# Kernel tuning notes

Measured on AMD Instinct MI355X. Metric: run time of the kernel, lower is better.

## Reference

```python
"""Two-layer hybrid decoder trunk with parallel gated token mixers.

Each layer: x += W_o( sum_b sigmoid(gate_b(h)) * P_b(mixer_b(h)) ), h = RMSNorm(x), then x += SwiGLU(RMSNorm(x)).
Mixers (all causal, all fed by ONE combined input projection of h):
  A: RWKV-7 time mixing (data-dependent decay, generalised delta-rule matrix state)
  B: multi-scale causal pooling (windows 2/4/8/16, mean minus self, per-group linear, per-channel scale)
  C: short gated convolution  B * conv3(C * u)
  D: sliding-window (128) grouped-query attention with per-head sinks, QK-norm and rotary
Inputs:  x (BATCH, SEQ, D_MODEL) float32, positions (BATCH, SEQ) int32, stacked per-layer weights.
Output:  (BATCH, SEQ, D_MODEL).
"""
import jax, jax.numpy as jnp
from jax import lax

D_MODEL = 1024
BATCH = 16
SEQ = 4096
DEPTH = 2

RW_HEADS = 8
RW_HEAD_DIM = 64
RW_W = RW_HEADS * RW_HEAD_DIM
DECAY_LORA = 64
ICLR_LORA = 64
GATE_LORA = 128
LNX_EPS = 64e-5
RW_COLS = 3 * RW_W + DECAY_LORA + ICLR_LORA + GATE_LORA
POOL_GROUPS = 4
POOL_W = 512
POOL_GW = POOL_W // POOL_GROUPS
POOL_WINDOWS = (2, 4, 8, 16)
POOL_MAXW = 16
CONV_W = 512
CONV_K = 3
ATT_HQ = 8
ATT_HKV = 2
ATT_G = ATT_HQ // ATT_HKV
ATT_HD = 64
ATT_WINDOW = 128
ATT_BLOCK = 128
ROPE_THETA = 10000.0
ATT_COLS = (ATT_HQ + 2 * ATT_HKV) * ATT_HD
N_BRANCH = 4
GATE_COLS = N_BRANCH * D_MODEL
IN_COLS = RW_COLS + POOL_W + 3 * CONV_W + ATT_COLS + GATE_COLS
IN_SPLITS = (RW_COLS, RW_COLS + POOL_W, RW_COLS + POOL_W + 3 * CONV_W, RW_COLS + POOL_W + 3 * CONV_W + ATT_COLS)
D_FF = ((8 * D_MODEL // 3 + 255) // 256) * 256
NORM_EPS = 1e-6


def rms_norm(x, g):
    xf = x.astype(jnp.float32)
    y = xf * lax.rsqrt(jnp.mean(xf * xf, axis=-1, keepdims=True) + NORM_EPS)
    return (y * g.astype(jnp.float32)).astype(x.dtype)


def token_shift(u):
    return jnp.pad(u, ((0, 0), (1, 0), (0, 0)))[:, :-1]


def wkv7_scan(r, decay, k, v, kk, a):
    b, s, h, n = r.shape

    def step(state, inp):
        r_t, w_t, k_t, v_t, kk_t, a_t = inp
        s_kk = jnp.einsum('bhij,bhj->bhi', state, kk_t)
        state = (state * w_t[:, :, None, :]
                 - s_kk[..., None] * (kk_t * a_t)[:, :, None, :]
                 + v_t[..., None] * k_t[:, :, None, :])
        y_t = jnp.einsum('bhij,bhj->bhi', state, r_t)
        return state, y_t

    xs = tuple(jnp.moveaxis(t, 1, 0) for t in (r, decay, k, v, kk, a))
    state0 = jnp.zeros((b, h, n, n), jnp.float32)
    _, ys = lax.scan(step, state0, xs)
    return jnp.moveaxis(ys, 0, 1)


def rwkv7_mixer(p, mu, w_decay_up, w0, a_up, a0, g_up, k_k, k_a, r_k, lnx_g, lnx_b):
    dt = p.dtype
    b, s, _ = p.shape
    p = p.astype(jnp.float32)
    p = p + (token_shift(p) - p) * mu.astype(jnp.float32)
    r, k, v, wd, ad, gd = jnp.split(
        p, [RW_W, 2 * RW_W, 3 * RW_W, 3 * RW_W + DECAY_LORA, 3 * RW_W + DECAY_LORA + ICLR_LORA], axis=-1)
    w = -jax.nn.softplus(-(w0 + jnp.tanh(wd) @ w_decay_up)) - 0.5
    decay = jnp.exp(-jnp.exp(w))
    a = jax.nn.sigmoid(a0 + ad @ a_up)
    g = jax.nn.sigmoid(gd) @ g_up
    heads = lambda t: t.reshape(b, s, RW_HEADS, RW_HEAD_DIM)
    kk = heads(k * k_k)
    kk = kk / jnp.maximum(jnp.sqrt(jnp.sum(kk * kk, axis=-1, keepdims=True)), 1e-12)
    k = k * (1.0 + (a - 1.0) * k_a)
    rh, kh, vh, ah = heads(r), heads(k), heads(v), heads(a)
    y = wkv7_scan(rh, heads(decay), kh, vh, kk, ah)
    mean = jnp.mean(y, axis=-1, keepdims=True)
    var = jnp.mean(jnp.square(y - mean), axis=-1, keepdims=True)
    y = ((y - mean) * lax.rsqrt(var + LNX_EPS)).reshape(b, s, RW_W) * lnx_g + lnx_b
    bonus = jnp.sum(rh * kh * r_k.astype(jnp.float32), axis=-1, keepdims=True) * vh
    y = y + bonus.reshape(b, s, RW_W)
    return (y * g).astype(dt)


def pool_mixer(u, pool_w, pool_scale):
    dt = u.dtype
    b, s, _ = u.shape
    uf = u.astype(jnp.float32)
    cs = jnp.cumsum(uf, axis=1)
    cs_pad = jnp.pad(cs, ((0, 0), (POOL_MAXW, 0), (0, 0)))
    t = jnp.arange(s)
    outs = []
    for gi, win in enumerate(POOL_WINDOWS):
        sl = slice(gi * POOL_GW, (gi + 1) * POOL_GW)
        lag = cs_pad[:, POOL_MAXW - win:POOL_MAXW - win + s, sl]
        count = jnp.minimum(t + 1, win).astype(jnp.float32)[None, :, None]
        outs.append((cs[..., sl] - lag) / count - uf[..., sl])
    z = jnp.stack(outs, axis=2)
    z = jnp.einsum('bsgc,gcd->bsgd', z, pool_w.astype(jnp.float32)).reshape(b, s, POOL_W)
    return (z * pool_scale.astype(jnp.float32)).astype(dt)


def causal_depthwise_conv(u, w):
    c = u.shape[-1]
    return lax.conv_general_dilated(
        u, w[:, None, :].astype(u.dtype), window_strides=(1,), padding=[(CONV_K - 1, 0)],
        dimension_numbers=('NWC', 'WIO', 'NWC'), feature_group_count=c)


def short_conv_mixer(p, conv_w):
    b_gate, c_gate, u = jnp.split(p, [CONV_W, 2 * CONV_W], axis=-1)
    return b_gate * causal_depthwise_conv(c_gate * u, conv_w)


def rope(x, positions):
    half = x.shape[-1] // 2
    inv = ROPE_THETA ** (-jnp.arange(half, dtype=jnp.float32) * 2.0 / x.shape[-1])
    ang = positions.astype(jnp.float32)[..., None] * inv
    cos, sin = jnp.cos(ang)[:, :, None, :], jnp.sin(ang)[:, :, None, :]
    x1, x2 = x[..., :half], x[..., half:]
    return jnp.concatenate([x1 * cos - x2 * sin, x2 * cos + x1 * sin], axis=-1)


def swa_sink_attention(p, positions, q_norm_g, k_norm_g, sinks):
    dt = p.dtype
    b, s, _ = p.shape
    q, k, v = jnp.split(p, [ATT_HQ * ATT_HD, (ATT_HQ + ATT_HKV) * ATT_HD], axis=-1)
    q = rope(rms_norm(q.reshape(b, s, ATT_HQ, ATT_HD), q_norm_g).astype(jnp.float32), positions)
    k = rope(rms_norm(k.reshape(b, s, ATT_HKV, ATT_HD), k_norm_g).astype(jnp.float32), positions)
    v = v.reshape(b, s, ATT_HKV, ATT_HD).astype(jnp.float32)
    nb = s // ATT_BLOCK
    qb = q.reshape(b, nb, ATT_BLOCK, ATT_HKV, ATT_G, ATT_HD)

    def with_prev(t):
        t = t.reshape(b, nb, ATT_BLOCK, ATT_HKV, ATT_HD)
        prev = jnp.pad(t, ((0, 0), (1, 0), (0, 0), (0, 0), (0, 0)))[:, :-1]
        return jnp.concatenate([prev, t], axis=2)

    kc, vc = with_prev(k), with_prev(v)
    scores = jnp.einsum('bnqkgd,bnjkd->bnkgqj', qb, kc) * (ATT_HD ** -0.5)
    qi = jnp.arange(ATT_BLOCK)[:, None] + ATT_BLOCK
    kj = jnp.arange(2 * ATT_BLOCK)[None, :]
    dist = qi - kj
    band = (dist >= 0) & (dist < ATT_WINDOW)
    has_prev = (jnp.arange(nb)[:, None, None] > 0) | (kj >= ATT_BLOCK)[None]
    mask = band[None] & has_prev
    scores = jnp.where(mask[None, :, None, None], scores, -jnp.inf)
    sink = sinks.astype(jnp.float32).reshape(ATT_HKV, ATT_G)[None, None, :, :, None, None]
    m = jnp.maximum(jnp.max(scores, axis=-1, keepdims=True), sink)
    e = jnp.exp(scores - m)
    probs = e / (jnp.sum(e, axis=-1, keepdims=True) + jnp.exp(sink - m))
    o = jnp.einsum('bnkgqj,bnjkd->bnqkgd', probs, vc).reshape(b, s, ATT_HQ * ATT_HD)
    return o.astype(dt)


def setup_inputs(seed: int = 0) -> dict:
    key = jax.random.key(seed)
    ks = jax.random.split(key, 32)
    f32 = jnp.float32
    nrm = lambda i, shape, scale: jax.random.normal(ks[i], shape, f32) * scale
    L = DEPTH
    x = jax.random.normal(ks[0], (BATCH, SEQ, D_MODEL), f32)
    offset = jax.random.randint(ks[1], (BATCH, 1), 0, 1024, dtype=jnp.int32)
    positions = offset + jnp.arange(SEQ, dtype=jnp.int32)[None, :]
    return {
        'x': x,
        'positions': positions,
        'norm1_g': 1.0 + nrm(2, (L, D_MODEL), 0.02),
        'w_in': nrm(3, (L, D_MODEL, IN_COLS), D_MODEL ** -0.5),
        'shift_mu': jax.random.uniform(ks[4], (L, RW_COLS), f32),
        'w_decay_up': nrm(5, (L, DECAY_LORA, RW_W), 0.1 * DECAY_LORA ** -0.5),
        'w0': jax.random.uniform(ks[6], (L, RW_W), f32, -5.0, -0.5),
        'a_up': nrm(7, (L, ICLR_LORA, RW_W), ICLR_LORA ** -0.5),
        'a0': nrm(8, (L, RW_W), 0.1),
        'g_up': nrm(9, (L, GATE_LORA, RW_W), GATE_LORA ** -0.5),
        'k_k': 0.85 + nrm(10, (L, RW_W), 0.05),
        'k_a': 1.0 + nrm(11, (L, RW_W), 0.05),
        'r_k': nrm(12, (L, RW_HEADS, RW_HEAD_DIM), 0.1),
        'lnx_g': 1.0 + nrm(13, (L, RW_W), 0.02),
        'lnx_b': nrm(14, (L, RW_W), 0.02),
        'w_rwkv_out': nrm(15, (L, RW_W, D_MODEL), RW_W ** -0.5),
        'pool_w': nrm(16, (L, POOL_GROUPS, POOL_GW, POOL_GW), POOL_GW ** -0.5),
        'pool_scale': 1.0 + nrm(17, (L, POOL_W), 0.1),
        'w_pool_out': nrm(18, (L, POOL_W, D_MODEL), POOL_W ** -0.5),
        'conv_w': nrm(19, (L, CONV_K, CONV_W), CONV_K ** -0.5),
        'w_conv_out': nrm(20, (L, CONV_W, D_MODEL), CONV_W ** -0.5),
        'q_norm_g': 1.0 + nrm(21, (L, ATT_HD), 0.02),
        'k_norm_g': 1.0 + nrm(22, (L, ATT_HD), 0.02),
        'sinks': nrm(23, (L, ATT_HQ), 1.0),
        'w_attn_out': nrm(24, (L, ATT_HQ * ATT_HD, D_MODEL), (ATT_HQ * ATT_HD) ** -0.5),
        'w_o': nrm(25, (L, D_MODEL, D_MODEL), D_MODEL ** -0.5),
        'norm2_g': 1.0 + nrm(26, (L, D_MODEL), 0.02),
        'w_ffn_gate': nrm(27, (L, D_MODEL, D_FF), D_MODEL ** -0.5),
        'w_ffn_up': nrm(28, (L, D_MODEL, D_FF), D_MODEL ** -0.5),
        'w_ffn_down': nrm(29, (L, D_FF, D_MODEL), D_FF ** -0.5),
    }


def reference(x, positions, norm1_g, w_in, shift_mu, w_decay_up, w0, a_up, a0, g_up, k_k, k_a, r_k,
              lnx_g, lnx_b, w_rwkv_out, pool_w, pool_scale, w_pool_out, conv_w, w_conv_out,
              q_norm_g, k_norm_g, sinks, w_attn_out, w_o, norm2_g, w_ffn_gate, w_ffn_up, w_ffn_down):
    b, s, d = x.shape
    for i in range(DEPTH):
        h = rms_norm(x, norm1_g[i])
        p = h @ w_in[i]
        p_rw, p_pool, p_conv, p_att, p_gate = jnp.split(p, IN_SPLITS, axis=-1)
        y_a = rwkv7_mixer(p_rw, shift_mu[i], w_decay_up[i], w0[i], a_up[i], a0[i], g_up[i],
                          k_k[i], k_a[i], r_k[i], lnx_g[i], lnx_b[i]) @ w_rwkv_out[i]
        y_b = pool_mixer(p_pool, pool_w[i], pool_scale[i]) @ w_pool_out[i]
        y_c = short_conv_mixer(p_conv, conv_w[i]) @ w_conv_out[i]
        y_d = swa_sink_attention(p_att, positions, q_norm_g[i], k_norm_g[i], sinks[i]) @ w_attn_out[i]
        gates = jax.nn.sigmoid(p_gate.astype(jnp.float32)).reshape(b, s, N_BRANCH, d).astype(x.dtype)
        mixed = (gates[:, :, 0] * y_a + gates[:, :, 1] * y_b
                 + gates[:, :, 2] * y_c + gates[:, :, 3] * y_d)
        x = x + mixed @ w_o[i]
        h = rms_norm(x, norm2_g[i])
        x = x + (jax.nn.silu(h @ w_ffn_gate[i]) * (h @ w_ffn_up[i])) @ w_ffn_down[i]
    return x
```

## Files before the change

### kernel.hip

```cpp
#include <hip/hip_runtime.h>
#include <hip/hip_cooperative_groups.h>
#include <cstdio>
#include <cstdint>
namespace cg = cooperative_groups;

#define LAS __attribute__((address_space(3)))
typedef unsigned short bf16_t;
typedef short bf16x8 __attribute__((ext_vector_type(8)));
typedef float f32x4 __attribute__((ext_vector_type(4)));
typedef float f32x2 __attribute__((ext_vector_type(2)));
typedef unsigned u32x4 __attribute__((ext_vector_type(4)));
typedef unsigned u32x2 __attribute__((ext_vector_type(2)));

constexpr int MTOK = 65536, SEQ = 4096, DM = 1024, NL = 2;
constexpr int RWC = 1792, INC = 8704, DFF = 2816;
constexpr int NTHR = 512;
constexpr size_t MiB = 1u << 20;
constexpr size_t OW_IN = 0, OW_LORA = 8912896, OW_BR = OW_LORA + 393216, OW_O = OW_BR + 2097152, OW_GU = OW_O + 1048576, OW_D = OW_GU + 5767168, LW_ELEMS = OW_D + 2883584;
constexpr size_t WS_W = 0, WS_BONUS = 82 * MiB, WS_ROPE = 84 * MiB, WS_H = 92 * MiB, WS_M3 = 220 * MiB, WS_PRW = 412 * MiB, WS_PPOOL = 636 * MiB,
                 WS_PCONV = 700 * MiB, WS_PATT = 892 * MiB, WS_ALORA = 988 * MiB, WS_END = 1020 * MiB;
constexpr size_t WS_LORA = 636 * MiB, WS_YRAW = 828 * MiB, WS_MA = 892 * MiB, WS_GSCR = 956 * MiB, WS_MIXED = 412 * MiB, WS_ACT = 220 * MiB;
static_assert(2 * LW_ELEMS * 2 <= WS_BONUS, "weights fit");
constexpr int LDS_BYTES = 147456;

struct Params { const void* in[30]; float* out; unsigned char* ws; int ph_lo, ph_hi; };

__device__ __forceinline__ unsigned cvt_pk_bf16(float lo, float hi) { unsigned r; asm volatile("v_cvt_pk_bf16_f32 %0, %1, %2" : "=v"(r) : "v"(lo), "v"(hi)); return r; }
__device__ __forceinline__ void unpack8(const u32x4 w, float (&f)[8]) {
    f[0] = __uint_as_float(w.x << 16); f[1] = __uint_as_float(w.x & 0xffff0000u); f[2] = __uint_as_float(w.y << 16); f[3] = __uint_as_float(w.y & 0xffff0000u);
    f[4] = __uint_as_float(w.z << 16); f[5] = __uint_as_float(w.z & 0xffff0000u); f[6] = __uint_as_float(w.w << 16); f[7] = __uint_as_float(w.w & 0xffff0000u);
}
__device__ __forceinline__ u32x4 pack8(const float (&f)[8]) { u32x4 w; w.x = cvt_pk_bf16(f[0], f[1]); w.y = cvt_pk_bf16(f[2], f[3]); w.z = cvt_pk_bf16(f[4], f[5]); w.w = cvt_pk_bf16(f[6], f[7]); return w; }
__device__ __forceinline__ u32x4 ld16(const bf16_t* p) { return *(const u32x4*)p; }
__device__ __forceinline__ void ld8f(const float* p, float (&f)[8]) { const f32x4 a = *(const f32x4*)p, b = *(const f32x4*)(p + 4); f[0] = a.x; f[1] = a.y; f[2] = a.z; f[3] = a.w; f[4] = b.x; f[5] = b.y; f[6] = b.z; f[7] = b.w; }
__device__ __forceinline__ float sigmoidf_(float x) { return 1.0f / (1.0f + __expf(-x)); }
__device__ __forceinline__ const void* karg(int idx) {
    const __attribute__((address_space(4))) unsigned long long* kp = (const __attribute__((address_space(4))) unsigned long long*)__builtin_amdgcn_kernarg_segment_ptr();
    asm volatile("" : "+s"(kp));
    return (const void*)kp[idx];
}
#define KWS ((unsigned char*)karg(31))
#define KOUT ((float*)karg(30))
__device__ __forceinline__ int tid_(int wv) { int t; asm volatile("v_mbcnt_lo_u32_b32 %0, -1, 0\n\tv_mbcnt_hi_u32_b32 %0, -1, %0" : "=v"(t)); return (wv << 6) | t; }
__device__ __forceinline__ int bid_() { int b = blockIdx.x; asm volatile("" : "+s"(b)); return b; }
__device__ __forceinline__ float dpp_sum8(float v) {
    v += __builtin_bit_cast(float, __builtin_amdgcn_mov_dpp(__builtin_bit_cast(int, v), 0xB1, 0xF, 0xF, true));
    v += __builtin_bit_cast(float, __builtin_amdgcn_mov_dpp(__builtin_bit_cast(int, v), 0x4E, 0xF, 0xF, true));
    v += __builtin_bit_cast(float, __builtin_amdgcn_mov_dpp(__builtin_bit_cast(int, v), 0x141, 0xF, 0xF, true));
    return v;
}

namespace pg {
constexpr int BM = 256, BK = 64, HALF = 128, HTB = HALF * BK * 2, NXCD = 8, WGM = 8;
__device__ __forceinline__ int lds_byte(int r, int c) { const int st = (r >> 4) * 2 + (c >> 5), rr = r & 15, cc = c & 31, ob = rr * 64 + cc * 2; return st * 1024 + (ob ^ (((ob >> 9) & 1) << 5)); }
__device__ __forceinline__ void stage_rc(int b, int& R, int& C) { const int st = b / 1024, sb = b % 1024, swz = sb ^ (((sb >> 9) & 1) << 5); R = (st >> 1) * 16 + swz / 64; C = (st & 1) * 32 + (swz % 64) / 2; }
__device__ __forceinline__ int perm32(int rho) { const int n = rho >> 4, i = rho & 15; return 8 * (i >> 2) + 4 * n + (i & 3); }

struct GUnit { const char* A; const char* B; unsigned lda2, ldb2; int nt, pm, pn, aux; };

__device__ __forceinline__ bool tile_order(int i, int G, int c, int nM, int nN, int& pm, int& pn) {
    const int nwg = nM * nN; const long L = (long)i * G + c; if (L >= nwg) return false;
    int wgid = (int)L; { const int q = nwg / NXCD, r = nwg % NXCD, xcd = wgid % NXCD, off = wgid / NXCD; wgid = (xcd < r ? xcd * (q + 1) : r * (q + 1) + (xcd - r) * q) + off; }
    const int nig = WGM * nN, gid = wgid / nig, fm = gid * WGM, gsz = (nM - fm) < WGM ? (nM - fm) : WGM;
    pm = fm + ((wgid % nig) % gsz); pn = (wgid % nig) / gsz; return true;
}
struct DenseSched {
    const char* A; const char* B; unsigned lda2, ldb2; int nt, nM, nN, G, c;
    __device__ __forceinline__ bool next(int i, GUnit& u) const {
        int pm, pn; if (!tile_order(i, G, c, nM, nN, pm, pn)) return false;
        u.A = A + (size_t)pm * 256 * lda2; u.B = B + (size_t)pn * 256 * ldb2; u.lda2 = lda2; u.ldb2 = ldb2; u.nt = nt; u.pm = pm; u.pn = pn; u.aux = 0; return true;
    }
};
struct BRSched {
    const char* H; const char* WIN; const char* MA; const char* M3; const char* WBR; int G, c;
    __device__ __forceinline__ bool next(int i, GUnit& u) const {
        int pm, pn; if (!tile_order(i >> 3, G, c, 256, 4, pm, pn)) return false;
        const int sub = i & 7, b = sub >> 1;
        if ((sub & 1) == 0) { u.A = H + (size_t)pm * 256 * 2048; u.lda2 = 2048; u.B = WIN + (size_t)(4608 + b * 1024 + pn * 256) * 2048; u.ldb2 = 2048; u.nt = 16; }
        else { if (b == 0) { u.A = MA + (size_t)pm * 256 * 1024; u.lda2 = 1024; } else { u.A = M3 + (size_t)(b - 1) * 1024 + (size_t)pm * 256 * 3072; u.lda2 = 3072; }
               u.B = WBR + (size_t)b * (1024 * 512 * 2) + (size_t)pn * 256 * 1024; u.ldb2 = 1024; u.nt = 8; }
        u.pm = pm; u.pn = pn; u.aux = sub; return true;
    }
};

template <class Epi, class Sched>
__device__ __forceinline__ void gemm_phase(LAS unsigned char* lds, const Sched& S, const Epi& E, const int wv) {
    const int tid = tid_(wv), wid = __builtin_amdgcn_readfirstlane(tid >> 6), lane = tid & 63, wr = wid >> 2, wc = wid & 3, fr = lane & 15, fq = lane >> 4;
    const size_t kstep = (size_t)(BK * 2);
    const unsigned ldsw = (unsigned)wid * 1024u;
    const int aoff = lds_byte(wr * 64 + fr, fq * 8), boff = lds_byte(wc * 32 + fr, fq * 8);
#define PG_SA(b, h) (((b) * 2 + (h)) * HTB)
#define PG_SB(b, h) ((4 + (b) * 2 + (h)) * HTB)
#define PG_STAGE(bufoff, gbase, voff, ld2) do { \
        __builtin_amdgcn_global_load_lds((const unsigned*)((const char*)(gbase) + (voff)), (LAS unsigned*)(lds + (bufoff) + ldsw), 16, 0, 0); \
        __builtin_amdgcn_global_load_lds((const unsigned*)((const char*)(gbase) + (size_t)64 * (ld2) + (voff)), (LAS unsigned*)(lds + (bufoff) + ldsw + 8192), 16, 0, 0); } while (0)
#define PG_LDA(dst, b, h) do { _Pragma("unroll") for (int m = 0; m < 4; ++m) _Pragma("unroll") for (int k = 0; k < 2; ++k) dst[m][k] = *(const LAS bf16x8*)(lds + PG_SA(b, h) + aoff + m * 2048 + k * 1024); } while (0)
#define PG_LDB(dst, b, h) do { _Pragma("unroll") for (int n = 0; n < 2; ++n) _Pragma("unroll") for (int k = 0; k < 2; ++k) dst[n][k] = *(const LAS bf16x8*)(lds + PG_SB(b, h) + boff + n * 2048 + k * 1024); } while (0)
#define PG_MMA(ai, bj, At, Bt) do { __builtin_amdgcn_s_setprio(1); _Pragma("unroll") for (int m = 0; m < 4; ++m) _Pragma("unroll") for (int n = 0; n < 2; ++n) _Pragma("unroll") for (int k = 0; k < 2; ++k) \
        acc[ai][bj][m][n] = __builtin_amdgcn_mfma_f32_16x16x32_bf16(Bt[n][k], At[m][k], acc[ai][bj][m][n], 0, 0, 0); __builtin_amdgcn_s_setprio(0); } while (0)
#define PG_WAIT_V(n) asm volatile("s_waitcnt vmcnt(" #n ")" ::: "memory")
#define PG_WAIT_L(n) asm volatile("s_waitcnt lgkmcnt(" #n ")" ::: "memory")
#define PG_BAR __builtin_amdgcn_s_barrier()
#define PG_SCHED __builtin_amdgcn_sched_barrier(0)
#define PG_BODY(a1, vA1, la1, a2, b2, vA2, vB2, la2, lb2) do { \
            const size_t hA1 = (size_t)128 * (la1), hA2 = (size_t)128 * (la2), hB2 = (size_t)128 * (lb2); \
            const char* a3 = (a2) + kstep; const char* b3 = (b2) + kstep; \
            PG_LDB(B0, 0, 0); PG_LDB(B1, 0, 1); PG_SCHED; PG_LDA(At, 0, 0); PG_STAGE(PG_SA(1, 1), (a1) + hA1, vA1, la1); \
            PG_WAIT_V(8); PG_WAIT_L(0); PG_BAR; PG_MMA(0, 0, At, B0); PG_MMA(0, 1, At, B1); PG_BAR; PG_SCHED; \
            PG_LDA(At, 0, 1); PG_STAGE(PG_SB(0, 0), (b2), vB2, lb2); PG_STAGE(PG_SB(0, 1), (b2) + hB2, vB2, lb2); PG_STAGE(PG_SA(0, 0), (a2), vA2, la2); \
            PG_WAIT_V(8); PG_WAIT_L(0); PG_BAR; PG_MMA(1, 0, At, B0); PG_MMA(1, 1, At, B1); PG_BAR; PG_SCHED; \
            PG_LDB(B0, 1, 0); PG_LDB(B1, 1, 1); PG_SCHED; PG_LDA(At, 1, 0); PG_STAGE(PG_SA(0, 1), (a2) + hA2, vA2, la2); \
            PG_WAIT_V(8); PG_WAIT_L(0); PG_BAR; PG_MMA(0, 0, At, B0); PG_MMA(0, 1, At, B1); PG_BAR; PG_SCHED; \
            PG_LDA(At, 1, 1); PG_STAGE(PG_SB(1, 0), b3, vB2, lb2); PG_STAGE(PG_SB(1, 1), b3 + hB2, vB2, lb2); PG_STAGE(PG_SA(1, 0), a3, vA2, la2); \
            PG_WAIT_V(8); PG_WAIT_L(0); PG_BAR; PG_MMA(1, 0, At, B0); PG_MMA(1, 1, At, B1); PG_BAR; PG_SCHED; } while (0)
    GUnit cur, nxt; int ui = 0;
    if (!S.next(0, cur)) return;
    f32x4 acc[2][2][4][2];
#pragma unroll
    for (int a = 0; a < 2; ++a)
#pragma unroll
        for (int b = 0; b < 2; ++b)
#pragma unroll
            for (int m = 0; m < 4; ++m)
#pragma unroll
                for (int n = 0; n < 2; ++n) acc[a][b][m][n] = (f32x4){0.f, 0.f, 0.f, 0.f};
    bf16x8 At[4][2], B0[2][2], B1[2][2];
    unsigned vAc, vBc;
    { int R0, C0; stage_rc(tid * 16, R0, C0); const int Rb0 = (R0 & ~31) + perm32(R0 & 31); vAc = (unsigned)R0 * cur.lda2 + (unsigned)C0 * 2u; vBc = (unsigned)Rb0 * cur.ldb2 + (unsigned)C0 * 2u; }
    {
        const char* cA = cur.A; const char* cB = cur.B; const size_t hA = (size_t)128 * cur.lda2, hB = (size_t)128 * cur.ldb2;
        PG_STAGE(PG_SB(0, 0), cB, vBc, cur.ldb2); PG_STAGE(PG_SB(0, 1), cB + hB, vBc, cur.ldb2); PG_STAGE(PG_SA(0, 0), cA, vAc, cur.lda2); PG_STAGE(PG_SA(0, 1), cA + hA, vAc, cur.lda2);
        if (wr == 1) PG_BAR;
        PG_WAIT_V(2); PG_BAR;
        PG_STAGE(PG_SB(1, 0), cB + kstep, vBc, cur.ldb2); PG_STAGE(PG_SA(1, 0), cA + kstep, vAc, cur.lda2); PG_STAGE(PG_SB(1, 1), cB + hB + kstep, vBc, cur.ldb2);
        PG_WAIT_V(6); PG_BAR;
    }
    for (;;) {
        const bool has_next = S.next(ui + 1, nxt);
        if (!has_next) nxt = cur;
        const int nt = cur.nt;
        const char* cA = cur.A; const char* cB = cur.B;
        for (int t = 0; t < nt - 2; t += 2)
            PG_BODY(cA + (size_t)(t + 1) * kstep, vAc, cur.lda2, cA + (size_t)(t + 2) * kstep, cB + (size_t)(t + 2) * kstep, vAc, vBc, cur.lda2, cur.ldb2);
        unsigned vAn, vBn;
        { int t2 = tid; asm volatile("" : "+v"(t2)); int R0, C0; stage_rc(t2 * 16, R0, C0); const int Rb0 = (R0 & ~31) + perm32(R0 & 31);
          vAn = (unsigned)R0 * nxt.lda2 + (unsigned)C0 * 2u; vBn = (unsigned)Rb0 * nxt.ldb2 + (unsigned)C0 * 2u; }
        PG_BODY(cA + (size_t)(nt - 1) * kstep, vAc, cur.lda2, nxt.A, nxt.B, vAn, vBn, nxt.lda2, nxt.ldb2);
        if (wr == 0) PG_BAR;
        E(acc, cur, wr, wc, fr, fq);
        if (!has_next) break;
#pragma unroll
        for (int a = 0; a < 2; ++a)
#pragma unroll
            for (int b = 0; b < 2; ++b)
#pragma unroll
                for (int m = 0; m < 4; ++m)
#pragma unroll
                    for (int n = 0; n < 2; ++n) acc[a][b][m][n] = (f32x4){0.f, 0.f, 0.f, 0.f};
        cur = nxt; vAc = vAn; vBc = vBn; ++ui;
        if (wr == 1) PG_BAR;
    }
    PG_WAIT_V(0);
    PG_BAR;
#undef PG_SA
#undef PG_SB
#undef PG_STAGE
#undef PG_LDA
#undef PG_LDB
#undef PG_MMA
#undef PG_WAIT_V
#undef PG_WAIT_L
#undef PG_BAR
#undef PG_SCHED
#undef PG_BODY
}
// ... 431 lines not shown
                    w0 = (f32x4){kkr[0] * inrm, kkr[1] * inrm, kkr[2] * inrm, kkr[3] * inrm}; w1 = (f32x4){kkr[4] * inrm, kkr[5] * inrm, kkr[6] * inrm, kkr[7] * inrm};
                    *(LAS f32x4*)(dst) = w0; *(LAS f32x4*)(dst + 4) = w1;
                    *(LAS f32x4*)(dst + 192) = (f32x4){w0[0] * al[0], w0[1] * al[1], w0[2] * al[2], w0[3] * al[3]}; *(LAS f32x4*)(dst + 196) = (f32x4){w1[0] * al[4], w1[1] * al[5], w1[2] * al[6], w1[3] * al[7]};
                    *(LAS f32x4*)(dst + 64) = (f32x4){dec[0], dec[1], dec[2], dec[3]}; *(LAS f32x4*)(dst + 68) = (f32x4){dec[4], dec[5], dec[6], dec[7]};
                    *(LAS f32x4*)(dst + 128) = (f32x4){kpr[0], kpr[1], kpr[2], kpr[3]}; *(LAS f32x4*)(dst + 132) = (f32x4){kpr[4], kpr[5], kpr[6], kpr[7]};
                    *(LAS f32x4*)(dst + 256) = (f32x4){r[0], r[1], r[2], r[3]}; *(LAS f32x4*)(dst + 260) = (f32x4){r[4], r[5], r[6], r[7]};
                    if ((cgi >> 2) == half) { LAS float* vd = inb + (n & 1) * TC * SROW + t_l * SROW + 320 + (c0 - 32 * half);
                        *(LAS f32x4*)(vd) = (f32x4){v[0], v[1], v[2], v[3]}; *(LAS f32x4*)(vd + 4) = (f32x4){v[4], v[5], v[6], v[7]}; }
                    if (half == 0 && cgi == 0) BONUS[m * 8 + head] = bon;
                }
            } else if (n >= 1 && n <= NCH) {
                const LAS float* src = inb + ((n - 1) & 1) * TC * SROW + seg * 4;
                const LAS float* vsrc = inb + ((n - 1) & 1) * TC * SROW + 320 + rr0;
                LAS float* yd = yb + ((n - 1) & 1) * TC * 32 + rr0;
#define SCAN_RD2(q_, tl_) do { const LAS float* s_ = src + (tl_) * SROW; kkq[q_] = *(const LAS f32x4*)(s_); dcq[q_] = *(const LAS f32x4*)(s_ + 64); kpq[q_] = *(const LAS f32x4*)(s_ + 128); \
                    bvq[q_] = *(const LAS f32x4*)(s_ + 192); rvq[q_] = *(const LAS f32x4*)(s_ + 256); vvq[q_] = *(const LAS f32x2*)(vsrc + (tl_) * SROW); } while (0)
                f32x4 kkq[4], dcq[4], kpq[4], bvq[4], rvq[4]; f32x2 vvq[4];
                SCAN_RD2(0, 0); SCAN_RD2(1, 1);
#pragma unroll 1
                for (int tl4 = 0; tl4 < TC; tl4 += 4) {
                    float yA[4], yB[4];
#pragma unroll
                    for (int u = 0; u < 4; ++u) {
                        { const int tn = tl4 + u + 2 < TC ? tl4 + u + 2 : TC - 1; SCAN_RD2((u + 2) & 3, tn); }
                        const f32x4 kk = kkq[u], dc = dcq[u], kp = kpq[u], bv = bvq[u], rv = rvq[u]; const f32x2 vv = vvq[u];
                        const f32x2 kk0 = (f32x2){kk[0], kk[1]}, kk1 = (f32x2){kk[2], kk[3]};
                        const f32x2 kp0 = (f32x2){kp[0], kp[1]}, kp1 = (f32x2){kp[2], kp[3]}, bv0 = (f32x2){bv[0], bv[1]}, bv1 = (f32x2){bv[2], bv[3]};
                        const f32x2 dc0 = (f32x2){dc[0], dc[1]}, dc1 = (f32x2){dc[2], dc[3]};
                        const f32x2 r0 = (f32x2){rv[0], rv[1]}, r1 = (f32x2){rv[2], rv[3]};
                        const f32x2 va = (f32x2){vv.x, vv.x}, vb = (f32x2){vv.y, vv.y};
                        f32x2 da = Sa0 * kk0; da += Sa1 * kk1; f32x2 db = Sb0 * kk0; db += Sb1 * kk1;
                        const float saa = dpp_sum16(da.x + da.y), sab = dpp_sum16(db.x + db.y);
                        const f32x2 na = (f32x2){-saa, -saa}, nb = (f32x2){-sab, -sab};
                        Sa0 = Sa0 * dc0 + (va * kp0 + na * bv0); Sa1 = Sa1 * dc1 + (va * kp1 + na * bv1);
                        Sb0 = Sb0 * dc0 + (vb * kp0 + nb * bv0); Sb1 = Sb1 * dc1 + (vb * kp1 + nb * bv1);
                        f32x2 ya = Sa0 * r0; ya += Sa1 * r1; f32x2 yb2 = Sb0 * r0; yb2 += Sb1 * r1;
                        yA[u] = dpp_sum16(ya.x + ya.y); yB[u] = dpp_sum16(yb2.x + yb2.y);
                    }
                    const float y0 = seg == 0 ? yA[0] : seg == 1 ? yA[1] : seg == 2 ? yA[2] : yA[3];
                    const float y1 = seg == 0 ? yB[0] : seg == 1 ? yB[1] : seg == 2 ? yB[2] : yB[3];
                    if (seg < 4) *(LAS f32x2*)(yd + (tl4 + seg) * 32) = (f32x2){y0, y1};
                }
#undef SCAN_RD2
            }
            __syncthreads();
        }
        { const int n = n2 + 1;
            if (wave >= 4) {
                if (n >= 2) {
                    const LAS float* ys = yb + (n & 1) * TC * 32 + t_l * 32 + cgi * 4;
                    const f32x4 yv = *(const LAS f32x4*)ys;
                    u32x2 w; w.x = cvt_pk_bf16(yv[0], yv[1]); w.y = cvt_pk_bf16(yv[2], yv[3]);
                    *(u32x2*)(YRAW + (size_t)(b * SEQ + (n - 2) * TC + t_l) * 512 + head * 64 + half * 32 + cgi * 4) = w;
                }
                if (n < NCH) {
                    if (n + 1 < NCH) SCAN_LOAD(raw, n + 1);
                    const size_t m = (size_t)b * SEQ + n * TC + t_l;
                    float mur[8], muk[8], muv[8], kkc[8], kac[8], rkc[8];
                    ld8f(mu, mur); ld8f(mu + 512, muk); ld8f(mu + 1024, muv); ld8f(ckk, kkc); ld8f(cka, kac); ld8f(crk, rkc);
                    float r[8], k[8], v[8], rp[8], kp[8], vp[8], sl[8], al[8];
                    unpack8(rawb[0], r); unpack8(rawb[1], k); unpack8(rawb[2], v); unpack8(rawb[3], rp); unpack8(rawb[4], kp); unpack8(rawb[5], vp); unpack8(rawb[6], sl); unpack8(rawb[7], al);
                    float kkr[8], ss = 0.f, bon = 0.f, dec[8], kpr[8];
#pragma unroll
                    for (int j = 0; j < 8; ++j) {
                        r[j] = r[j] + (rp[j] - r[j]) * mur[j]; k[j] = k[j] + (kp[j] - k[j]) * muk[j]; v[j] = v[j] + (vp[j] - v[j]) * muv[j];
                        dec[j] = __expf(-0.6065306597126334f * sl[j]);
                        kkr[j] = k[j] * kkc[j]; ss += kkr[j] * kkr[j];
                        kpr[j] = k[j] * (1.0f + (al[j] - 1.0f) * kac[j]);
                        bon += r[j] * kpr[j] * rkc[j];
                    }
                    ss = dpp_sum8(ss); bon = dpp_sum8(bon);
                    const float inrm = 1.0f / fmaxf(sqrtf(ss), 1e-12f);
                    LAS float* dst = inb + (n & 1) * TC * SROW + t_l * SROW + c0;
                    f32x4 w0, w1;
                    w0 = (f32x4){kkr[0] * inrm, kkr[1] * inrm, kkr[2] * inrm, kkr[3] * inrm}; w1 = (f32x4){kkr[4] * inrm, kkr[5] * inrm, kkr[6] * inrm, kkr[7] * inrm};
                    *(LAS f32x4*)(dst) = w0; *(LAS f32x4*)(dst + 4) = w1;
                    *(LAS f32x4*)(dst + 192) = (f32x4){w0[0] * al[0], w0[1] * al[1], w0[2] * al[2], w0[3] * al[3]}; *(LAS f32x4*)(dst + 196) = (f32x4){w1[0] * al[4], w1[1] * al[5], w1[2] * al[6], w1[3] * al[7]};
                    *(LAS f32x4*)(dst + 64) = (f32x4){dec[0], dec[1], dec[2], dec[3]}; *(LAS f32x4*)(dst + 68) = (f32x4){dec[4], dec[5], dec[6], dec[7]};
                    *(LAS f32x4*)(dst + 128) = (f32x4){kpr[0], kpr[1], kpr[2], kpr[3]}; *(LAS f32x4*)(dst + 132) = (f32x4){kpr[4], kpr[5], kpr[6], kpr[7]};
                    *(LAS f32x4*)(dst + 256) = (f32x4){r[0], r[1], r[2], r[3]}; *(LAS f32x4*)(dst + 260) = (f32x4){r[4], r[5], r[6], r[7]};
                    if ((cgi >> 2) == half) { LAS float* vd = inb + (n & 1) * TC * SROW + t_l * SROW + 320 + (c0 - 32 * half);
                        *(LAS f32x4*)(vd) = (f32x4){v[0], v[1], v[2], v[3]}; *(LAS f32x4*)(vd + 4) = (f32x4){v[4], v[5], v[6], v[7]}; }
                    if (half == 0 && cgi == 0) BONUS[m * 8 + head] = bon;
                }
            } else if (n >= 1 && n <= NCH) {
                const LAS float* src = inb + ((n - 1) & 1) * TC * SROW + seg * 4;
                const LAS float* vsrc = inb + ((n - 1) & 1) * TC * SROW + 320 + rr0;
                LAS float* yd = yb + ((n - 1) & 1) * TC * 32 + rr0;
#define SCAN_RD2(q_, tl_) do { const LAS float* s_ = src + (tl_) * SROW; kkq[q_] = *(const LAS f32x4*)(s_); dcq[q_] = *(const LAS f32x4*)(s_ + 64); kpq[q_] = *(const LAS f32x4*)(s_ + 128); \
                    bvq[q_] = *(const LAS f32x4*)(s_ + 192); rvq[q_] = *(const LAS f32x4*)(s_ + 256); vvq[q_] = *(const LAS f32x2*)(vsrc + (tl_) * SROW); } while (0)
                f32x4 kkq[4], dcq[4], kpq[4], bvq[4], rvq[4]; f32x2 vvq[4];
                SCAN_RD2(0, 0); SCAN_RD2(1, 1);
#pragma unroll 1
                for (int tl4 = 0; tl4 < TC; tl4 += 4) {
                    float yA[4], yB[4];
#pragma unroll
                    for (int u = 0; u < 4; ++u) {
                        { const int tn = tl4 + u + 2 < TC ? tl4 + u + 2 : TC - 1; SCAN_RD2((u + 2) & 3, tn); }
                        const f32x4 kk = kkq[u], dc = dcq[u], kp = kpq[u], bv = bvq[u], rv = rvq[u]; const f32x2 vv = vvq[u];
                        const f32x2 kk0 = (f32x2){kk[0], kk[1]}, kk1 = (f32x2){kk[2], kk[3]};
                        const f32x2 kp0 = (f32x2){kp[0], kp[1]}, kp1 = (f32x2){kp[2], kp[3]}, bv0 = (f32x2){bv[0], bv[1]}, bv1 = (f32x2){bv[2], bv[3]};
                        const f32x2 dc0 = (f32x2){dc[0], dc[1]}, dc1 = (f32x2){dc[2], dc[3]};
                        const f32x2 r0 = (f32x2){rv[0], rv[1]}, r1 = (f32x2){rv[2], rv[3]};
                        const f32x2 va = (f32x2){vv.x, vv.x}, vb = (f32x2){vv.y, vv.y};
                        f32x2 da = Sa0 * kk0; da += Sa1 * kk1; f32x2 db = Sb0 * kk0; db += Sb1 * kk1;
                        const float saa = dpp_sum16(da.x + da.y), sab = dpp_sum16(db.x + db.y);
                        const f32x2 na = (f32x2){-saa, -saa}, nb = (f32x2){-sab, -sab};
                        Sa0 = Sa0 * dc0 + (va * kp0 + na * bv0); Sa1 = Sa1 * dc1 + (va * kp1 + na * bv1);
                        Sb0 = Sb0 * dc0 + (vb * kp0 + nb * bv0); Sb1 = Sb1 * dc1 + (vb * kp1 + nb * bv1);
                        f32x2 ya = Sa0 * r0; ya += Sa1 * r1; f32x2 yb2 = Sb0 * r0; yb2 += Sb1 * r1;
                        yA[u] = dpp_sum16(ya.x + ya.y); yB[u] = dpp_sum16(yb2.x + yb2.y);
                    }
                    const float y0 = seg == 0 ? yA[0] : seg == 1 ? yA[1] : seg == 2 ? yA[2] : yA[3];
                    const float y1 = seg == 0 ? yB[0] : seg == 1 ? yB[1] : seg == 2 ? yB[2] : yB[3];
                    if (seg < 4) *(LAS f32x2*)(yd + (tl4 + seg) * 32) = (f32x2){y0, y1};
                }
#undef SCAN_RD2
            }
            __syncthreads();
        }
        }
#undef SCAN_LOAD
    }
}

__device__ __forceinline__ void post_phase(const Params& p, int l, const int wv) {
    const int gt = bid_() * NTHR + tid_(wv), NGT = gridDim.x * NTHR;
    const bf16_t* PRW = (const bf16_t*)(KWS + WS_PRW); const bf16_t* LORA = (const bf16_t*)(KWS + WS_LORA); const bf16_t* YRAW = (const bf16_t*)(KWS + WS_YRAW);
    const float* BONUS = (const float*)(KWS + WS_BONUS); bf16_t* MA = (bf16_t*)(KWS + WS_MA);
    const float* muv = (const float*)karg(4) + l * RWC + 1024; const float* lg = (const float*)karg(13) + l * 512; const float* lb = (const float*)karg(14) + l * 512;
    for (int idx = gt; idx < MTOK * 64; idx += NGT) {
        const int m = idx >> 6, c = (idx & 63) * 8, head = c >> 6, t = m & (SEQ - 1);
        float y[8], cur[8], prv[8], mm[8], g[8], gg[8], bb[8], o[8];
        unpack8(ld16(YRAW + (size_t)m * 512 + c), y);
        float s = 0.f;
#pragma unroll
        for (int j = 0; j < 8; ++j) s += y[j];
        const float mean = dpp_sum8(s) * (1.0f / 64.0f);
        float q = 0.f;
#pragma unroll
        for (int j = 0; j < 8; ++j) { y[j] -= mean; q += y[j] * y[j]; }
        const float rstd = 1.0f / sqrtf(dpp_sum8(q) * (1.0f / 64.0f) + 64e-5f);
        unpack8(ld16(PRW + (size_t)m * RWC + 1024 + c), cur);
        if (t > 0) unpack8(ld16(PRW + (size_t)(m - 1) * RWC + 1024 + c), prv); else { _Pragma("unroll") for (int j = 0; j < 8; ++j) prv[j] = 0.f; }
        ld8f(muv + c, mm); ld8f(lg + c, gg); ld8f(lb + c, bb);
        unpack8(ld16(LORA + (size_t)m * 1536 + 1024 + c), g);
        const float bon = BONUS[(size_t)m * 8 + head];
#pragma unroll
        for (int j = 0; j < 8; ++j) { const float vs = cur[j] + (prv[j] - cur[j]) * mm[j]; o[j] = (y[j] * rstd * gg[j] + bb[j] + bon * vs) * g[j]; }
        *(u32x4*)(MA + (size_t)m * 512 + c) = pack8(o);
    }
}

__global__ void __launch_bounds__(NTHR, 2) hybrid_fwd(Params p) {
    extern __shared__ __attribute__((aligned(16))) unsigned char lds_raw[];
    LAS unsigned char* lds = (LAS unsigned char*)lds_raw;
    cg::grid_group grid = cg::this_grid();
    const int wv = __builtin_amdgcn_readfirstlane((int)threadIdx.x >> 6);
    const int G = gridDim.x;
    const int lo = p.ph_lo, hi = p.ph_hi;
#define RUN(k) (lo <= (k) && (k) < hi)
#ifndef REPEAT_MASK
#define REPEAT_MASK 0
#endif
#define REP(k) _Pragma("unroll 1") for (int rep_ = 0; rep_ < 1 + ((REPEAT_MASK >> (k)) & 1); ++rep_)
#define SYNC(k) do { if (RUN(k) && RUN((k) + 1)) grid.sync(); } while (0)
    if (RUN(0)) {
        prologue_phase(p, lds, wv);
        norm_phase((const float*)karg(0), (const float*)karg(2), (bf16_t*)(KWS + WS_H), wv);
    }
    SYNC(0);
#pragma unroll 1
    for (int l = 0; l < NL; ++l) {
        const int pb = 1 + 11 * l;
        const char* wl = (const char*)(KWS + WS_W) + (size_t)l * LW_ELEMS * 2;
        if (RUN(pb + 0)) REP(0) {
            pg::DenseSched S{(const char*)(KWS + WS_H), wl + OW_IN * 2, 2048u, 2048u, 16, 256, 18, G, bid_()};
            pg::EpiIn E{(bf16_t*)(KWS + WS_PRW), (bf16_t*)(KWS + WS_PPOOL), (bf16_t*)(KWS + WS_PCONV), (bf16_t*)(KWS + WS_PATT)};
            pg::gemm_phase(lds, S, E, wv);
        }
        SYNC(pb + 0);
        if (RUN(pb + 1)) REP(1) mix1_phase(p, l, lds, wv);
        SYNC(pb + 1);
        if (RUN(pb + 2)) REP(2) {
            pg::DenseSched S{(const char*)(KWS + WS_ALORA), wl + OW_LORA * 2, 512u, 512u, 4, 256, 6, G, bid_()};
            pg::EpiLora E{(bf16_t*)(KWS + WS_LORA), (const float*)karg(6) + l * 512, (const float*)karg(8) + l * 512};
            pg::gemm_phase(lds, S, E, wv);
        }
        SYNC(pb + 2);
        if (RUN(pb + 3)) REP(3) scan_phase(p, l, lds, wv);
        SYNC(pb + 3);
        if (RUN(pb + 4)) REP(4) post_phase(p, l, wv);
        SYNC(pb + 4);
        if (RUN(pb + 5)) REP(5) {
            const int c = bid_();
            pg::BRSched S{(const char*)(KWS + WS_H), wl + OW_IN * 2, (const char*)(KWS + WS_MA), (const char*)(KWS + WS_M3), wl + OW_BR * 2, G, c};
            pg::EpiBR E{(u32x4*)(KWS + WS_GSCR + (size_t)c * 131072), (bf16_t*)(KWS + WS_MIXED)};
            pg::gemm_phase(lds, S, E, wv);
        }
        SYNC(pb + 5);
        if (RUN(pb + 6)) {
            pg::DenseSched S{(const char*)(KWS + WS_MIXED), wl + OW_O * 2, 2048u, 2048u, 16, 256, 4, G, bid_()};
            pg::EpiRes E{l == 0 ? (const float*)karg(0) : (const float*)KOUT, KOUT};
            pg::gemm_phase(lds, S, E, wv);
        }
        SYNC(pb + 6);
        if (RUN(pb + 7)) REP(7) norm_phase(KOUT, (const float*)karg(26) + l * DM, (bf16_t*)(KWS + WS_H), wv);
        SYNC(pb + 7);
        if (RUN(pb + 8)) REP(8) {
            pg::DenseSched S{(const char*)(KWS + WS_H), wl + OW_GU * 2, 2048u, 2048u, 16, 256, 22, G, bid_()};
            pg::EpiGU E{(bf16_t*)(KWS + WS_ACT)};
            pg::gemm_phase(lds, S, E, wv);
        }
        SYNC(pb + 8);
        if (RUN(pb + 9)) {
            pg::DenseSched S{(const char*)(KWS + WS_ACT), wl + OW_D * 2, (unsigned)(DFF * 2), (unsigned)(DFF * 2), 44, 256, 4, G, bid_()};
            pg::EpiRes E{(const float*)KOUT, KOUT};
            pg::gemm_phase(lds, S, E, wv);
        }
        SYNC(pb + 9);
        if (RUN(pb + 10) && l + 1 < NL) norm_phase(KOUT, (const float*)karg(2) + (l + 1) * DM, (bf16_t*)(KWS + WS_H), wv);
        SYNC(pb + 10);
    }
#undef RUN
#undef SYNC
}

constexpr int N_PHASES = 1 + 11 * NL - 1;

extern "C" void kernel_launch(void* const* d_in, const int* in_sizes, int n_in, void* d_out, int out_size, void* d_ws, size_t ws_size, hipStream_t stream) {
    static int grid = 0;
    if (grid == 0) {
        if (n_in != 30 || out_size != MTOK * DM || ws_size < WS_END) { fprintf(stderr, "kernel_launch: unexpected shapes (n_in %d out %d ws %zu)\n", n_in, out_size, ws_size); grid = -1; return; }
        int dev = 0, cus = 0, per_cu = 0;
        (void)hipGetDevice(&dev); (void)hipDeviceGetAttribute(&cus, hipDeviceAttributeMultiprocessorCount, dev);
        (void)hipFuncSetAttribute((const void*)hybrid_fwd, hipFuncAttributeMaxDynamicSharedMemorySize, LDS_BYTES);
        (void)hipOccupancyMaxActiveBlocksPerMultiprocessor(&per_cu, (const void*)hybrid_fwd, NTHR, LDS_BYTES);
        if (per_cu < 1) { fprintf(stderr, "kernel_launch: occupancy query says %d blocks/CU\n", per_cu); per_cu = 1; }
        (void)hipGetLastError();
        grid = cus;
    }
    if (grid < 0) return;
    Params p{};
    for (int i = 0; i < 30; ++i) p.in[i] = d_in[i];
    p.out = (float*)d_out; p.ws = (unsigned char*)d_ws;
#ifdef MULTI_LAUNCH
    for (int ph = 0; ph < N_PHASES; ++ph) { p.ph_lo = ph; p.ph_hi = ph + 1; hipLaunchKernelGGL(hybrid_fwd, dim3(grid), dim3(NTHR), LDS_BYTES, stream, p); }
#else
    p.ph_lo = 0; p.ph_hi = N_PHASES;
    void* args[] = {&p};
    hipError_t e = hipLaunchCooperativeKernel((const void*)hybrid_fwd, dim3(grid), dim3(NTHR), args, LDS_BYTES, stream);
    if (e != hipSuccess) fprintf(stderr, "cooperative launch failed: %s (grid %d)\n", hipGetErrorString(e), grid);
#endif
}
```

Measured before the change: 9.071 ms.

## Replace cooperative grid sync with hierarchical per-XCD atomic barrier

```diff
diff --git a/kernel.hip b/kernel.hip
--- a/kernel.hip
+++ b/kernel.hip
@@ -19,8 +19,9 @@
 constexpr size_t OW_IN = 0, OW_LORA = 8912896, OW_BR = OW_LORA + 393216, OW_O = OW_BR + 2097152, OW_GU = OW_O + 1048576, OW_D = OW_GU + 5767168, LW_ELEMS = OW_D + 2883584;
 constexpr size_t WS_W = 0, WS_BONUS = 82 * MiB, WS_ROPE = 84 * MiB, WS_H = 92 * MiB, WS_M3 = 220 * MiB, WS_PRW = 412 * MiB, WS_PPOOL = 636 * MiB,
                  WS_PCONV = 700 * MiB, WS_PATT = 892 * MiB, WS_ALORA = 988 * MiB, WS_END = 1020 * MiB;
+constexpr size_t WS_CTL = 81 * MiB;
 constexpr size_t WS_LORA = 636 * MiB, WS_YRAW = 828 * MiB, WS_MA = 892 * MiB, WS_GSCR = 956 * MiB, WS_MIXED = 412 * MiB, WS_ACT = 220 * MiB;
-static_assert(2 * LW_ELEMS * 2 <= WS_BONUS, "weights fit");
+static_assert(2 * LW_ELEMS * 2 <= 81 * MiB, "weights fit below the control words");
 constexpr int LDS_BYTES = 147456;
 
 struct Params { const void* in[30]; float* out; unsigned char* ws; int ph_lo, ph_hi; };
@@ -758,6 +759,63 @@
     }
 }
 
+
+#define XB_TMO      128
+#define XB_XCNT(j)  (256  + 64 * (j))
+#define XB_XSUB(j)  (1280 + 64 * (j))
+#define XB_XGEN(j)  (2304 + 64 * (j))
+#define XB_TOP      3328
+#define XB_TOPGEN   3392
+#define XCD_BAR_WORDS 3456
+#define XB_SPIN_CAP (1u << 18)
+__device__ __forceinline__ unsigned xb_ld(unsigned* p)              { return __hip_atomic_load(p, __ATOMIC_RELAXED, __HIP_MEMORY_SCOPE_AGENT); }
+__device__ __forceinline__ unsigned xb_add(unsigned* p, unsigned v) { return __hip_atomic_fetch_add(p, v, __ATOMIC_RELAXED, __HIP_MEMORY_SCOPE_AGENT); }
+__device__ __forceinline__ unsigned xb_xcc_id() { return (unsigned)__builtin_amdgcn_s_getreg((3 << 11) | 20) & 0xFu; }
+#define XB_SPIN(cond, bar) do { unsigned _sp = 0; while (cond) { __builtin_amdgcn_s_sleep(1); \
+    if ((++_sp & 255u) == 0u) { if (xb_ld(&(bar)[XB_TMO])) break; if (_sp > XB_SPIN_CAP) { atomicAdd(&(bar)[XB_TMO], 1u); break; } } } } while (0)
+struct XcdBarrier { unsigned* bar; unsigned x; volatile LAS unsigned* st; };
+__device__ __forceinline__ void xcd_barrier_complete(unsigned* bar, unsigned x, unsigned& nloc, unsigned& nx) {
+    const unsigned G = gridDim.x * gridDim.y * gridDim.z;
+    unsigned sum, cnt, mine, sp = 0u;
+    for (;;) {
+        sum = 0u; cnt = 0u; mine = 0u;
+#pragma unroll
+        for (unsigned j = 0; j < 16; ++j) { const unsigned c = xb_ld(&bar[XB_XCNT(j)]); sum += c; cnt += (c > 0u) ? 1u : 0u; mine = (j == x) ? c : mine; }
+        if (sum == G) break;
+        __builtin_amdgcn_s_sleep(1);
+        if ((++sp & 255u) == 0u) { if (xb_ld(&bar[XB_TMO])) break; if (sp > XB_SPIN_CAP) { atomicAdd(&bar[XB_TMO], 1u); break; } }
+    }
+    nloc = mine > 0u ? mine : 1u; nx = cnt > 0u ? cnt : 1u;
+}
+__device__ __forceinline__ void xcd_barrier(const XcdBarrier& b, const int wv) {
+    asm volatile("s_waitcnt vmcnt(0)" ::: "memory");
+    __syncthreads();
+    if (tid_(wv) == 0) {
+        unsigned* bar = b.bar;
+        __builtin_amdgcn_s_waitcnt(0);
+        unsigned nloc = b.st[0], nx = b.st[1];
+        if (nloc == 0u) { xcd_barrier_complete(bar, b.x, nloc, nx); b.st[0] = nloc; b.st[1] = nx; }
+        const unsigned old = xb_add(&bar[XB_XSUB(b.x)], 1u);
+        const unsigned gen = old / nloc;
+        if (old + 1u == (gen + 1u) * nloc) {
+            __builtin_amdgcn_fence(__ATOMIC_RELEASE, "agent");
+            asm volatile("s_waitcnt vmcnt(0)" ::: "memory");
+            const unsigned og = xb_add(&bar[XB_TOP], 1u);
+            const unsigned tg = og / nx;
+            if (og + 1u == (tg + 1u) * nx) xb_add(&bar[XB_TOPGEN], 1u);
+            else XB_SPIN(xb_ld(&bar[XB_TOPGEN]) == tg, bar);
+            __builtin_amdgcn_fence(__ATOMIC_ACQUIRE, "agent");
+            xb_add(&bar[XB_XGEN(b.x)], 1u);
+            asm volatile("s_waitcnt vmcnt(0)" ::: "memory");
+        } else {
+            XB_SPIN(xb_ld(&bar[XB_XGEN(b.x)]) == gen, bar);
+            __builtin_amdgcn_fence(__ATOMIC_ACQUIRE, "agent");
+            asm volatile("s_waitcnt vmcnt(0)" ::: "memory");
+        }
+    }
+    __syncthreads();
+}
+
 __global__ void __launch_bounds__(NTHR, 2) hybrid_fwd(Params p) {
     extern __shared__ __attribute__((aligned(16))) unsigned char lds_raw[];
     LAS unsigned char* lds = (LAS unsigned char*)lds_raw;
@@ -770,12 +828,15 @@
 #define REPEAT_MASK 0
 #endif
 #define REP(k) _Pragma("unroll 1") for (int rep_ = 0; rep_ < 1 + ((REPEAT_MASK >> (k)) & 1); ++rep_)
-#define SYNC(k) do { if (RUN(k) && RUN((k) + 1)) grid.sync(); } while (0)
+#define SYNC(k) do { if (RUN(k) && RUN((k) + 1)) xcd_barrier(xbar, wv); } while (0)
+    XcdBarrier xbar; xbar.bar = (unsigned*)(KWS + WS_CTL); xbar.x = xb_xcc_id(); xbar.st = (volatile LAS unsigned*)(lds + LDS_BYTES - 16);
+    { const int t0 = tid_(wv); if (t0 < 2) xbar.st[t0] = 0u;
+      if (bid_() == 0) for (int i = t0; i < XCD_BAR_WORDS; i += NTHR) xbar.bar[i] = 0u; }
     if (RUN(0)) {
         prologue_phase(p, lds, wv);
         norm_phase((const float*)karg(0), (const float*)karg(2), (bf16_t*)(KWS + WS_H), wv);
     }
-    SYNC(0);
+    if (RUN(0) && RUN(1)) { grid.sync(); if (tid_(wv) == 0) (void)xb_add(&xbar.bar[XB_XCNT(xbar.x)], 1u); }
 #pragma unroll 1
     for (int l = 0; l < NL; ++l) {
         const int pb = 1 + 11 * l;
```

Measured after the change: 8.815 ms. 1.03x faster.
